# Optimization experiments

Hardware: AMD Instinct MI355X
Metric: run time of the kernel (lower is better)

## Reference

```python
"""Hybrid decoder layer with two parallel causal token mixers on one RMS-normalised input.
Branch A: dilated sliding-window attention (LongNet-style mixture of dilations (128,1),(512,4),(2048,16)) with a shared T5 relative-position bias.
Branch B: chunkwise-parallel mLSTM matrix memory (xLSTM).
Both branches come from one combined input projection, each has a SiLU gate path, each is projected to D_MODEL,
merged by per-channel sigmoid gates, then one output projection, residual add, final RMSNorm.
Input x: (BATCH, SEQ, D_MODEL) float32. Output: (BATCH, SEQ, D_MODEL).
"""
import math
import jax
import jax.numpy as jnp
from jax import lax

D_MODEL = 1024
BATCH = 8
SEQ = 4096
DEPTH = 1

A_HEADS = 16
A_HEAD_DIM = 64
A_WIDTH = A_HEADS * A_HEAD_DIM
DILATED_PATTERNS = ((128, 1), (512, 4), (2048, 16))
N_BUCKETS = 32
MAX_EXACT = N_BUCKETS // 2
MAX_DISTANCE = 2048
M_HEADS = 4
M_WIDTH = 2 * D_MODEL
M_HEAD_DIM = M_WIDTH // M_HEADS
CONV_K = 4
QKV_BLOCK = 4
CHUNK = 64
EPS = 1e-6
N_IN = 4 * A_WIDTH + 3 * M_WIDTH + 2 * D_MODEL
SPLIT_POINTS = (A_WIDTH, 2 * A_WIDTH, 3 * A_WIDTH, 4 * A_WIDTH, 4 * A_WIDTH + M_WIDTH, 4 * A_WIDTH + 2 * M_WIDTH, 4 * A_WIDTH + 3 * M_WIDTH)


def rmsnorm(x, g):
    xf = x.astype(jnp.float32)
    y = xf * lax.rsqrt(jnp.mean(xf * xf, axis=-1, keepdims=True) + EPS)
    return (y * g.astype(jnp.float32)).astype(x.dtype)


def t5_bucket(dist):
    large = MAX_EXACT + (jnp.log(jnp.maximum(dist, MAX_EXACT).astype(jnp.float32) / MAX_EXACT)
                         / math.log(MAX_DISTANCE / MAX_EXACT) * (N_BUCKETS - MAX_EXACT)).astype(jnp.int32)
    return jnp.where(dist < MAX_EXACT, dist, jnp.minimum(large, N_BUCKETS - 1))


def dilated_band_attention(q, k, v, rel_bias, window, dilation):
    '''Query t attends to t, t-d, t-2d, ..., t-window. Keys are gathered by stride d
    (residue-major reshape), giving a band of window//d steps on each stride-d subsequence.
    Returns per-position output (B,S,H,dh), row max (B,S,H) and softmax denominator (B,S,H).'''
    B, S, H, dh = q.shape
    band = window // dilation
    span = band * dilation
    s_pad = -(-S // span) * span
    L = s_pad // dilation
    nb = L // band

    def to_blocks(t):
        t = jnp.pad(t, ((0, 0), (0, s_pad - S), (0, 0), (0, 0)))
        t = t.reshape(B, L, dilation, H, dh).transpose(0, 2, 3, 1, 4)
        return t.reshape(B, dilation, H, nb, band, dh)

    def with_prev(t):
        prev = jnp.pad(t, ((0, 0), (0, 0), (0, 0), (1, 0), (0, 0), (0, 0)))[:, :, :, :-1]
        return jnp.concatenate([prev, t], axis=4)

    qb = to_blocks(q)
    kc = with_prev(to_blocks(k))
    vc = with_prev(to_blocks(v))
    logits = jnp.einsum('brhnqc,brhnkc->brhnqk', qb, kc, preferred_element_type=jnp.float32) * (dh ** -0.5)
    qi = jnp.arange(band)[:, None]
    kj = jnp.arange(2 * band)[None, :]
    delta = qi + band - kj
    bias = rel_bias.astype(jnp.float32)[t5_bucket(jnp.clip(delta, 0, band) * dilation)]
    bias = jnp.transpose(bias, (2, 0, 1))[:, None]
    key_pos = jnp.arange(nb)[:, None, None] * band + kj[None] - band
    valid = (delta >= 0) & (delta <= band) & (key_pos >= 0)
    logits = jnp.where(valid, logits + bias, -jnp.inf)
    m = jnp.max(logits, axis=-1)
    p = jnp.exp(logits - m[..., None])
    s = jnp.sum(p, axis=-1)
    o = jnp.einsum('brhnqk,brhnkc->brhnqc', p, vc.astype(jnp.float32)) / s[..., None]

    def from_blocks(t):
        t = t.reshape((B, dilation, H, L) + t.shape[5:])
        t = jnp.moveaxis(t, 3, 1)
        return t.reshape((B, s_pad, H) + t.shape[4:])[:, :S]

    return from_blocks(o), from_blocks(m), from_blocks(s)


def dilated_attention(q, k, v, rel_bias):
    B, S, H, dh = q.shape
    outs = [dilated_band_attention(q, k, v, rel_bias, w, d) for (w, d) in DILATED_PATTERNS]
    o = jnp.stack([t[0] for t in outs])
    m = jnp.stack([t[1] for t in outs])
    s = jnp.stack([t[2] for t in outs])
    wgt = jnp.exp(m - jnp.max(m, axis=0, keepdims=True)) * s
    out = jnp.sum(wgt[..., None] * o, axis=0) / jnp.sum(wgt, axis=0)[..., None]
    return out.reshape(B, S, H * dh)


def causal_depthwise_conv(x, w, b):
    S = x.shape[1]
    xp = jnp.pad(x, ((0, 0), (CONV_K - 1, 0), (0, 0)))
    y = b
    for tap in range(CONV_K):
        y = y + xp[:, tap:tap + S] * w[tap]
    return y


def block_diag_proj(x, w):
    B, S, C = x.shape
    return jnp.einsum('bsgi,gio->bsgo', x.reshape(B, S, C // QKV_BLOCK, QKV_BLOCK), w).reshape(B, S, C)


def mlstm_chunkwise(q, k, v, li, lf):
    '''Stabilised mLSTM: C_t = f_t C_{t-1} + i_t v_t k_t^T, n_t = f_t n_{t-1} + i_t k_t,
    h_t = (C_t q_t) / max(|n_t . q_t|, 1), i_t = exp(li_t), f_t = exp(lf_t), running-max stabiliser m.
    q, k, v: (B,S,H,dh); li, lf: (B,S,H). Returns (B,S,H,dh) float32.'''
    B, S, H, dh = q.shape
    nc = S // CHUNK

    def chunks(t):
        t = t.astype(jnp.float32).reshape((B, nc, CHUNK, H) + t.shape[3:])
        return jnp.moveaxis(jnp.moveaxis(t, 1, 0), 3, 2)

    qc, kc, vc = chunks(q), chunks(k) * (dh ** -0.5), chunks(v)
    lic, lfc = chunks(li), chunks(lf)
    tril = jnp.tril(jnp.ones((CHUNK, CHUNK), dtype=bool))

    def step(carry, xs):
        C, n, m = carry
        qt, kt, vt, it, ft = xs
        b = jnp.cumsum(ft, axis=-1)
        g = b[..., -1]
        D = jnp.where(tril, b[..., :, None] - b[..., None, :] + it[..., None, :], -jnp.inf)
        inter = b + m[..., None]
        m_t = jnp.maximum(inter, jnp.max(D, axis=-1))
        qk = jnp.einsum('bhtd,bhsd->bhts', qt, kt) * jnp.exp(D - m_t[..., None])
        w_inter = jnp.exp(inter - m_t)
        num = w_inter[..., None] * jnp.einsum('bhtd,bhde->bhte', qt, C) + jnp.einsum('bhts,bhse->bhte', qk, vt)
        den = w_inter * jnp.einsum('bhtd,bhd->bht', qt, n) + jnp.sum(qk, axis=-1)
        h = num / jnp.maximum(jnp.abs(den), jnp.exp(-m_t))[..., None]
        to_end = g[..., None] - b + it
        m_new = jnp.maximum(g + m, jnp.max(to_end, axis=-1))
        w_s = jnp.exp(to_end - m_new[..., None])
        decay = jnp.exp(g + m - m_new)
        C_new = decay[..., None, None] * C + jnp.einsum('bhsd,bhse->bhde', kt * w_s[..., None], vt)
        n_new = decay[..., None] * n + jnp.einsum('bhs,bhsd->bhd', w_s, kt)
        return (C_new, n_new, m_new), h

    init = (jnp.zeros((B, H, dh, dh), jnp.float32), jnp.zeros((B, H, dh), jnp.float32), jnp.zeros((B, H), jnp.float32))
    _, h = lax.scan(step, init, (qc, kc, vc, lic, lfc))
    return jnp.transpose(h, (1, 0, 3, 2, 4)).reshape(B, S, H, dh)


def mlstm_branch(x_m, z_m, o_m, conv_w, conv_b, wq, wk, wv, w_if, b_if, head_norm_g, skip):
    B, S, _ = x_m.shape
    x_c = jax.nn.silu(causal_depthwise_conv(x_m, conv_w, conv_b))
    q = block_diag_proj(x_c, wq)
    k = block_diag_proj(x_c, wk)
    v = block_diag_proj(x_m, wv)
    gate_pre = (jnp.concatenate([q, k, v], axis=-1) @ w_if + b_if).astype(jnp.float32)
    li = gate_pre[..., :M_HEADS]
    lf = jax.nn.log_sigmoid(gate_pre[..., M_HEADS:])
    heads = lambda t: t.reshape(B, S, M_HEADS, M_HEAD_DIM)
    h = mlstm_chunkwise(heads(q), heads(k), heads(v), li, lf)
    h = jax.nn.sigmoid(heads(o_m).astype(jnp.float32)) * h
    mu = jnp.mean(h, axis=-1, keepdims=True)
    var = jnp.mean(jnp.square(h - mu), axis=-1, keepdims=True)
    h = (h - mu) * lax.rsqrt(var + EPS) * head_norm_g.astype(jnp.float32).reshape(M_HEADS, M_HEAD_DIM)
    h = h.reshape(B, S, M_WIDTH) + skip * x_c
    return h * jax.nn.silu(z_m)


def setup_inputs(seed: int = 0) -> dict:
    key = jax.random.key(seed)
    ks = jax.random.split(key, 20)
    nrm = lambda k, shape, scale: jax.random.normal(k, shape, jnp.float32) * scale
    n_blocks = M_WIDTH // QKV_BLOCK
    x = nrm(ks[0], (BATCH, SEQ, D_MODEL), 1.0)
    norm_in_g = 1.0 + nrm(ks[1], (DEPTH, D_MODEL), 0.02)
    w_in = nrm(ks[2], (DEPTH, D_MODEL, N_IN), D_MODEL ** -0.5)
    gate_b = nrm(ks[3], (DEPTH, 2 * D_MODEL), 0.01)
    conv_w = nrm(ks[4], (DEPTH, CONV_K, M_WIDTH), CONV_K ** -0.5)
    conv_b = nrm(ks[5], (DEPTH, M_WIDTH), 0.01)
    wq_m = nrm(ks[6], (DEPTH, n_blocks, QKV_BLOCK, QKV_BLOCK), QKV_BLOCK ** -0.5)
    wk_m = nrm(ks[7], (DEPTH, n_blocks, QKV_BLOCK, QKV_BLOCK), QKV_BLOCK ** -0.5)
    wv_m = nrm(ks[8], (DEPTH, n_blocks, QKV_BLOCK, QKV_BLOCK), QKV_BLOCK ** -0.5)
    w_if = nrm(ks[9], (DEPTH, 3 * M_WIDTH, 2 * M_HEADS), (3 * M_WIDTH) ** -0.5)
    b_if = jnp.concatenate([nrm(ks[10], (DEPTH, M_HEADS), 0.1),
                            jnp.linspace(3.0, 6.0, M_HEADS)[None] + nrm(ks[11], (DEPTH, M_HEADS), 0.01)], axis=-1)
    head_norm_g = 1.0 + nrm(ks[12], (DEPTH, M_WIDTH), 0.02)
    skip_m = 1.0 + nrm(ks[13], (DEPTH, M_WIDTH), 0.02)
    w_pa = nrm(ks[14], (DEPTH, A_WIDTH, D_MODEL), A_WIDTH ** -0.5)
    w_pb = nrm(ks[15], (DEPTH, M_WIDTH, D_MODEL), M_WIDTH ** -0.5)
    w_out = nrm(ks[16], (DEPTH, D_MODEL, D_MODEL), D_MODEL ** -0.5)
    rel_bias = nrm(ks[17], (N_BUCKETS, A_HEADS), 0.3)
    norm_out_g = 1.0 + nrm(ks[18], (D_MODEL,), 0.02)
    return {'x': x, 'norm_in_g': norm_in_g, 'w_in': w_in, 'gate_b': gate_b, 'conv_w': conv_w, 'conv_b': conv_b,
            'wq_m': wq_m, 'wk_m': wk_m, 'wv_m': wv_m, 'w_if': w_if, 'b_if': b_if, 'head_norm_g': head_norm_g,
            'skip_m': skip_m, 'w_pa': w_pa, 'w_pb': w_pb, 'w_out': w_out, 'rel_bias': rel_bias, 'norm_out_g': norm_out_g}


def reference(x, norm_in_g, w_in, gate_b, conv_w, conv_b, wq_m, wk_m, wv_m, w_if, b_if, head_norm_g,
              skip_m, w_pa, w_pb, w_out, rel_bias, norm_out_g):
    B, S, _ = x.shape
    h = x
    for layer in range(DEPTH):
        xn = rmsnorm(h, norm_in_g[layer])
        proj = xn @ w_in[layer]
        q_a, k_a, v_a, z_a, x_m, z_m, o_m, gates = jnp.split(proj, SPLIT_POINTS, axis=-1)
        to_heads = lambda t: t.reshape(B, S, A_HEADS, A_HEAD_DIM)
        y_a = dilated_attention(to_heads(q_a), to_heads(k_a), to_heads(v_a), rel_bias)
        y_a = (y_a * jax.nn.silu(z_a)) @ w_pa[layer]
        y_m = mlstm_branch(x_m, z_m, o_m, conv_w[layer], conv_b[layer], wq_m[layer], wk_m[layer], wv_m[layer],
                           w_if[layer], b_if[layer], head_norm_g[layer], skip_m[layer]) @ w_pb[layer]
        g = jax.nn.sigmoid(gates.astype(jnp.float32) + gate_b[layer])
        g_a, g_m = jnp.split(g, 2, axis=-1)
        merged = g_a * y_a + g_m * y_m
        h = h + (merged @ w_out[layer]).astype(h.dtype)
    return rmsnorm(h, norm_out_g)
```

## Files before the change

kernel.hip:

```cpp
#define MK_ONE_LAUNCH 1
#include <hip/hip_runtime.h>
#include <hip/hip_cooperative_groups.h>
#include <cstdio>
#include <cstdint>
namespace cg = cooperative_groups;
#define LAS __attribute__((address_space(3)))
#define GAS __attribute__((address_space(1)))
typedef unsigned short bf16;
typedef unsigned v4u __attribute__((ext_vector_type(4)));
typedef unsigned v2u __attribute__((ext_vector_type(2)));
typedef float f32x4 __attribute__((ext_vector_type(4)));
typedef float f32x16 __attribute__((ext_vector_type(16)));
typedef short bf16x8 __attribute__((ext_vector_type(8)));
typedef short s16x4 __attribute__((ext_vector_type(4)));
typedef float f32x2_t __attribute__((ext_vector_type(2)));
typedef __bf16 bf16x2_t __attribute__((ext_vector_type(2)));

constexpr int NWAVES = 8, NTHR = 512;
constexpr int BATCH = 8, SEQ = 4096, DM = 1024, MTOK = BATCH * SEQ;
constexpr int AH = 16, AHD = 64, AW = 1024;
constexpr int MH = 4, MHD = 512, MW = 2048;
constexpr int NIN = 12288;
constexpr int C_QA = 0, C_KA = 1024, C_VA = 2048, C_ZA = 3072, C_XM = 4096, C_ZM = 6144, C_OM = 8192, C_G = 10240;
constexpr int CHUNK = 64, NCHUNK = SEQ / CHUNK;
// ... 442 lines not shown
        unsigned xcp[4][4], xmp[4][4], qtp[4][4];
        float prev_xc[4], prev_q[4];
#pragma unroll
        for (int tl = 0; tl < 8; ++tl) {
            float xc[4], qt[4];
#pragma unroll
            for (int i = 0; i < 4; ++i) {
                float a = cb[i];
#pragma unroll
                for (int tap = 0; tap < 4; ++tap) a += cw[tap][i] * xmv[tl + tap][i];
                xc[i] = siluf_(a);
            }
#pragma unroll
            for (int i2 = 0; i2 < 4; ++i2) qt[i2] = xc[0] * Gm[0][i2] + xc[1] * Gm[1][i2] + xc[2] * Gm[2][i2] + xc[3] * Gm[3][i2];
            if (tl & 1) {
#pragma unroll
                for (int i = 0; i < 4; ++i) { xcp[i][tl >> 1] = pk2(prev_xc[i], xc[i]); qtp[i][tl >> 1] = pk2(prev_q[i], qt[i]); xmp[i][tl >> 1] = pk2(xmv[tl + 2][i], xmv[tl + 3][i]); }
            } else {
#pragma unroll
                for (int i = 0; i < 4; ++i) { prev_xc[i] = xc[i]; prev_q[i] = qt[i]; }
            }
        }
#pragma unroll
        for (int i = 0; i < 4; ++i) {
            const int off = (4 * g6 + i) * TP + 16 * tp;
            *(LAS v4u*)(lds + XC_OFF + off) = (v4u){xcp[i][0], xcp[i][1], xcp[i][2], xcp[i][3]};
            *(LAS v4u*)(lds + XM_OFF + off) = (v4u){xmp[i][0], xmp[i][1], xmp[i][2], xmp[i][3]};
            *(LAS v4u*)(lds + QT_OFF + off) = (v4u){qtp[i][0], qtp[i][1], qtp[i][2], qtp[i][3]};
        }
        __syncthreads();
        {
            const size_t ibase = ((size_t)((b * 4 + h) * 64 + c) * 64 + 32 * hh) * 1024;
#pragma unroll
            for (int k = 0; k < 4; ++k) {
                const int id = tid + 512 * k, f = id >> 6, L = id & 63;
                const int row = 32 * (f >> 2) + (L & 31), colb = (16 * (f & 3) + 4 * (L >> 5)) * 2;
                const v2u k0 = *(const LAS v2u*)(lds + XC_OFF + row * TP + colb), k1 = *(const LAS v2u*)(lds + XC_OFF + row * TP + colb + 16);
                const v2u v0 = *(const LAS v2u*)(lds + XM_OFF + row * TP + colb), v1 = *(const LAS v2u*)(lds + XM_OFF + row * TP + colb + 16);
                *(v4u*)((char*)T.kimg + ibase + (size_t)id * 16) = (v4u){k0.x, k0.y, k1.x, k1.y};
                *(v4u*)((char*)T.vimg + ibase + (size_t)id * 16) = (v4u){v0.x, v0.y, v1.x, v1.y};
            }
#pragma unroll
            for (int k = 0; k < 4; ++k) {
                const int f = 4 * w + k, tt = f & 1, cb0 = 16 * (f >> 1) + 4 * hi + q4;
                const LAS unsigned char* pq = lds + QT_OFF + cb0 * TP + (32 * tt + 16 * gidx + 4 * p4) * 2;
                const s16x4 lo = tr_read(pq), hi4 = tr_read(pq + 8 * TP);
                *(bf16x8*)((char*)T.qimg + ibase + (size_t)f * 1024 + lane * 16) = cat8(lo, hi4);
            }
        }
#pragma unroll
        for (int ks = 0; ks < 8; ++ks) {
            const int crow0 = 128 * kh + 16 * ks + 8 * hi + q4;
            const LAS unsigned char* pa = lds + XC_OFF + crow0 * TP + (32 * si + 16 * gidx + 4 * p4) * 2;
            const LAS unsigned char* pb = lds + QT_OFF + crow0 * TP + (32 * ti + 16 * gidx + 4 * p4) * 2;
            const bf16x8 af = cat8(tr_read(pa), tr_read(pa + 4 * TP));
            const bf16x8 bfr = cat8(tr_read(pb), tr_read(pb + 4 * TP));
            sacc = MFMA32(af, bfr, sacc);
        }
#pragma unroll
        for (int ks = 0; ks < 4; ++ks) {
            const int crow1 = 64 * kq + 16 * ks + 8 * hi + q4;
            const LAS unsigned char* pc_ = lds + XC_OFF + crow1 * TP + (32 * ti + 16 * gidx + 4 * p4) * 2;
            const LAS unsigned char* pm_ = lds + XM_OFF + crow1 * TP + (32 * ti + 16 * gidx + 4 * p4) * 2;
            const bf16x8 ac = cat8(tr_read(pc_), tr_read(pc_ + 4 * TP));
            const bf16x8 am = cat8(tr_read(pm_), tr_read(pm_ + 4 * TP));
            const int c0 = 512 * h + 256 * hh + 64 * kq + 16 * ks + 8 * hi;
            const bf16x8 bc = *(const bf16x8*)(T.WcT + (l31 & 7) * 2048 + c0);
            const bf16x8 bm = *(const bf16x8*)(T.WmT + (l31 & 7) * 2048 + c0);
            gacc = MFMA32(ac, bc, gacc);
            gacc = MFMA32(am, bm, gacc);
        }
    }
    if (l31 < 8) {
#pragma unroll
        for (int r = 0; r < 16; ++r) ((LAS float*)(lds + GRED_OFF))[(kq * 64 + 32 * ti + crow(r, hi)) * 8 + l31] = gacc[r];
    }
    __syncthreads();
    if (kh == 1) {
#pragma unroll
        for (int g4 = 0; g4 < 4; ++g4) *(LAS f32x4*)(lds + RED_OFF + ((w & 3) * 4 + g4) * 1024 + lane * 16) = (f32x4){sacc[4 * g4], sacc[4 * g4 + 1], sacc[4 * g4 + 2], sacc[4 * g4 + 3]};
    }
    __syncthreads();
    { const LAS float* gr = (const LAS float*)(lds + GRED_OFF);
      T.gp[((size_t)h * MTOK + tok0) * 8 + tid] = gr[tid] + gr[512 + tid] + gr[1024 + tid] + gr[1536 + tid]; }
    if (kh == 0) {
        float tot[16];
#pragma unroll
        for (int g4 = 0; g4 < 4; ++g4) {
            const f32x4 o = *(const LAS f32x4*)(lds + RED_OFF + ((w & 3) * 4 + g4) * 1024 + lane * 16);
            tot[4 * g4] = sacc[4 * g4] + o[0]; tot[4 * g4 + 1] = sacc[4 * g4 + 1] + o[1]; tot[4 * g4 + 2] = sacc[4 * g4 + 2] + o[2]; tot[4 * g4 + 3] = sacc[4 * g4 + 3] + o[3];
        }
        char* sp = (char*)T.S + (size_t)((b * 4 + h) * 64 + c) * 8192;
#pragma unroll
        for (int kk = 0; kk < 2; ++kk)
            *(bf16x8*)(sp + ((2 * si + kk) * 2 + ti) * 1024 + lane * 16) = pack8(tot[8 * kk], tot[8 * kk + 1], tot[8 * kk + 2], tot[8 * kk + 3], tot[8 * kk + 4], tot[8 * kk + 5], tot[8 * kk + 6], tot[8 * kk + 7]);
    }
    __syncthreads();
}
DI void phase(LAS unsigned char* lds, const Tensors& T, int G, int blk, int wv) {
    for (int u = blk; u < BATCH * NCHUNK * MH; u += G) unit(lds, T, u, wv);
}
}
namespace mscan {
constexpr int P_OFF = 0;
constexpr int V_OFF = 131072;
constexpr int DEN_OFF = V_OFF + 16384;
constexpr int NS_OFF = DEN_OFF + 4096;
constexpr int NSB_OFF = NS_OFF + 2048;
constexpr int TMP_OFF = NSB_OFF + 1024, SCW_OFF = TMP_OFF + 128, LDS_BYTES = SCW_OFF + 8 * 640;
static_assert(LDS_BYTES <= 163840 - 16, "scan LDS");
struct Tensors { const bf16* q; const bf16* k; const bf16* v; const bf16* S; const float* gp; const float* bif; float* scal; bf16* hm; };

DI float logsigmoid_(float x) { return fminf(x, 0.f) - log1pf(__expf(-fabsf(x))); }
DI void unpack8(bf16x8 f, float (&o)[8]) {
    const v4u u = __builtin_bit_cast(v4u, f);
    o[0] = bflo(u.x); o[1] = bfhi(u.x); o[2] = bflo(u.y); o[3] = bfhi(u.y); o[4] = bflo(u.z); o[5] = bfhi(u.z); o[6] = bflo(u.w); o[7] = bfhi(u.w);
}

DI void unit(LAS unsigned char* lds, const Tensors& T, int bh, int es, int tid_in) {
    const int tid_ = wg_tid_local(tid_in);
    const int tid = tid_, lane = tid & 63, l31 = lane & 31, hi = lane >> 5, wid = __builtin_amdgcn_readfirstlane(tid >> 6);
    const int b = bh >> 2, h = bh & 3;
    LAS float* sTmp = (LAS float*)(lds + TMP_OFF);
    float* scal = T.scal + (size_t)bh * 3 * SEQ;
    {
        float li[8], cs[8];
        const float bi = T.bif[h], bf_ = T.bif[4 + h];
        float run = 0.f;
        const float* gpb = T.gp + (size_t)b * SEQ * 8 + h;
        const unsigned toff = (unsigned)tid * 64u;
#pragma unroll
        for (int k = 0; k < 8; ++k) { li[k] = bi; cs[k] = bf_; }
#pragma unroll
        for (int hh = 0; hh < 4; ++hh) {
            const float* p = gpb + (size_t)hh * MTOK * 8;
#pragma unroll
            for (int k = 0; k < 8; ++k) { li[k] += p[toff + k * 8]; cs[k] += p[toff + k * 8 + 4]; }
        }
#pragma unroll
        for (int k = 0; k < 8; ++k) { run += logsigmoid_(cs[k]); cs[k] = run; }
        float inc = run;
#pragma unroll
        for (int o = 1; o < 64; o <<= 1) { const float t = bperm(inc, lane >= o ? lane - o : lane); if (lane >= o) inc += t; }
        if (lane == 63) sTmp[wid] = inc;
        __syncthreads();
        float base = inc - run;
        for (int w2 = 0; w2 < wid; ++w2) base += sTmp[w2];
        __syncthreads();
        float av[8], mloc = -3.0e38f, cm[8];
#pragma unroll
        for (int k = 0; k < 8; ++k) { cs[k] += base; av[k] = li[k] - cs[k]; mloc = fmaxf(mloc, av[k]); cm[k] = mloc; }
        float minc = mloc;
#pragma unroll
        for (int o = 1; o < 64; o <<= 1) { const float t = bperm(minc, lane >= o ? lane - o : lane); if (lane >= o) minc = fmaxf(minc, t); }
        if (lane == 63) sTmp[wid] = minc;
        __syncthreads();
        float mbase = bperm(minc, lane > 0 ? lane - 1 : 0); if (lane == 0) mbase = -3.0e38f;
        for (int w2 = 0; w2 < wid; ++w2) mbase = fmaxf(mbase, sTmp[w2]);
#pragma unroll
        for (int k = 0; k < 8; ++k) {
            const float Mt = fmaxf(mbase, cm[k]);
            scal[0 * SEQ + 8 * tid + k] = av[k]; scal[1 * SEQ + 8 * tid + k] = Mt; scal[2 * SEQ + 8 * tid + k] = __expf(-(cs[k] + Mt));
        }
        ((LAS float*)(lds + NS_OFF))[tid] = 0.f; ((LAS unsigned short*)(lds + NSB_OFF))[tid] = 0;
        __threadfence();
        __syncthreads();
    }
    f32x16 cst[2][2];
#pragma unroll
    for (int id = 0; id < 2; ++id)
#pragma unroll
        for (int ie = 0; ie < 2; ++ie) cst[id][ie] = (f32x16){};
    const char* qb = (const char*)T.q + (size_t)bh * NCHUNK * 65536 + (size_t)wid * 8192;
    const char* kb = (const char*)T.k + (size_t)bh * NCHUNK * 65536 + (size_t)wid * 8192;
    const char* vb = (const char*)T.v + (size_t)bh * NCHUNK * 65536 + (size_t)es * 8192 + (size_t)wid * 1024;
    const char* sb = (const char*)T.S + (size_t)bh * NCHUNK * 8192 + (size_t)(wid & 3) * 2048;
    const unsigned loff = (unsigned)lane * 16u;
    const float* sa = scal; const float* sm = scal + SEQ; const float* sthr = scal + 2 * SEQ;
    bf16* hg = T.hm + (size_t)b * SEQ * 2048 + 512 * h + 64 * es;
    int zv = 0; asm volatile("" : "+v"(zv));
    float Mc = sm[zv];
    LAS float* sca = (LAS float*)(lds + SCW_OFF) + wid * 160;
    LAS float* nsw = (LAS float*)(lds + NS_OFF) + 64 * wid; LAS unsigned short* nsb = (LAS unsigned short*)(lds + NSB_OFF) + 64 * wid;
    bf16x8 fb[16]; bf16x8 sf[2]; bf16x8 vnext;
    float a_l, m_l, thr_l;
#pragma unroll
    for (int g = 0; g < 8; ++g) fb[g] = *(const bf16x8*)(qb + g * 1024 + loff);
#pragma unroll
    for (int g = 0; g < 8; ++g) fb[8 + g] = *(const bf16x8*)(kb + ((g & 1) * 4 + (g >> 1)) * 1024 + loff);
    sf[0] = *(const bf16x8*)(sb + loff); sf[1] = *(const bf16x8*)(sb + 1024 + loff);
    *(LAS bf16x8*)(lds + V_OFF + wid * 1024 + lane * 16) = *(const bf16x8*)(vb + loff);
    a_l = sa[lane]; m_l = sm[lane]; thr_l = sthr[lane];
    __syncthreads();
#pragma unroll 1
    for (int c = 0; c < NCHUNK; ++c) {
        const int cur = c & 1;
        LAS float* denp = (LAS float*)(lds + DEN_OFF) + cur * 512;
        LAS unsigned char* pbuf = lds + P_OFF + cur * 65536;
        const LAS unsigned char* vcur = lds + V_OFF + cur * 8192; LAS unsigned char* vnxt = lds + V_OFF + (cur ^ 1) * 8192;
        const int cn = (c + 1 < NCHUNK) ? c + 1 : c;
        const char* qn_ = qb + (size_t)cn * 65536; const char* kn_ = kb + (size_t)cn * 65536; const char* sn_ = sb + (size_t)cn * 8192;
        vnext = *(const bf16x8*)(vb + (size_t)cn * 65536 + loff);
        const float Mc2 = bperm(m_l, 63 + zv);
        const float Mt0 = bperm(m_l, l31), Mt1 = bperm(m_l, 32 + l31);
        const float thr0 = bperm(thr_l, l31), thr1 = bperm(thr_l, 32 + l31);
        { const float cwl = __expf(a_l - Mc2); sca[lane] = a_l; sca[64 + lane] = cwl; ((LAS unsigned short*)(sca + 128))[lane] = (unsigned short)(pk2(cwl, 0.f) & 0xffffu); }
        a_l = sa[64 * cn + lane]; m_l = sm[64 * cn + lane]; thr_l = sthr[64 * cn + lane];
        const int ksw = wid & 3, iew = wid >> 2;
        bf16x8 pf[2]; float psum[2];
        {
            const f32x4 aown0 = *(const LAS f32x4*)(sca + 16 * ksw + 4 * hi), aown1 = *(const LAS f32x4*)(sca + 16 * ksw + 8 + 4 * hi);
            const float aw[8] = {aown0[0], aown0[1], aown0[2], aown0[3], aown1[0], aown1[1], aown1[2], aown1[3]};
#pragma unroll
            for (int tt = 0; tt < 2; ++tt) {
                const int t = 32 * tt + l31; const float Mt = tt ? Mt1 : Mt0;
                float sv[8]; unpack8(sf[tt], sv);
                float pw[8]; float ps = 0.f;
#pragma unroll
                for (int j = 0; j < 8; ++j) { const int s = 16 * ksw + 8 * (j >> 2) + 4 * hi + (j & 3); pw[j] = (s <= t) ? sv[j] * __expf(aw[j] - Mt) : 0.f; ps += pw[j]; }
                pf[tt] = pack8(pw[0], pw[1], pw[2], pw[3], pw[4], pw[5], pw[6], pw[7]);
                psum[tt] = ps;
            }
            sf[0] = *(const bf16x8*)(sn_ + loff); sf[1] = *(const bf16x8*)(sn_ + 1024 + loff);
        }
        const float rs0 = __expf(Mc - Mt0), rs1 = __expf(Mc - Mt1);
#pragma unroll
        for (int ie = 0; ie < 2; ++ie) {
            f32x16 ao[2]; ao[0] = (f32x16){}; ao[1] = (f32x16){};
            float qn[2] = {0.f, 0.f};
#pragma unroll
            for (int id = 0; id < 2; ++id)
#pragma unroll
                for (int s = 0; s < 2; ++s) {
                    const int g0 = (id * 2 + s) * 2;
                    const bf16x8 cb = pack8(cst[id][ie][8 * s + 0], cst[id][ie][8 * s + 1], cst[id][ie][8 * s + 2], cst[id][ie][8 * s + 3], cst[id][ie][8 * s + 4], cst[id][ie][8 * s + 5], cst[id][ie][8 * s + 6], cst[id][ie][8 * s + 7]);
                    ao[0] = MFMA32(cb, fb[g0], ao[0]);
                    ao[1] = MFMA32(cb, fb[g0 + 1], ao[1]);
                    if (ie == 0) {
                        const v2u n0 = *(const LAS v2u*)(nsb + 32 * id + 16 * s + 4 * hi), n1 = *(const LAS v2u*)(nsb + 32 * id + 16 * s + 8 + 4 * hi);
#pragma unroll
                        for (int tt = 0; tt < 2; ++tt) {
                            const v4u qv = __builtin_bit_cast(v4u, fb[g0 + tt]);
                            float q_ = qn[tt];
                            q_ = dot2bf(qv.x, n0.x, q_); q_ = dot2bf(qv.y, n0.y, q_); q_ = dot2bf(qv.z, n1.x, q_); q_ = dot2bf(qv.w, n1.y, q_);
                            qn[tt] = q_;
                        }
                    } else {
                        fb[g0] = *(const bf16x8*)(qn_ + g0 * 1024 + loff);
                        fb[g0 + 1] = *(const bf16x8*)(qn_ + (g0 + 1) * 1024 + loff);
                    }
                    __builtin_amdgcn_sched_barrier(0);
                }
            if (ie == 0) {
                float d0 = rs0 * qn[0] + (wid < 4 ? psum[0] : 0.f), d1 = rs1 * qn[1] + (wid < 4 ? psum[1] : 0.f);
                d0 += bperm(d0, lane ^ 32); d1 += bperm(d1, lane ^ 32);
                if (hi == 0) { denp[wid * 64 + l31] = d0; denp[wid * 64 + 32 + l31] = d1; }
            }
#pragma unroll
            for (int r = 0; r < 16; ++r) { ao[0][r] *= rs0; ao[1][r] *= rs1; }
            if (ie == iew) {
                const bf16x8 vown = *(const LAS bf16x8*)(vcur + (iew * 4 + ksw) * 1024 + lane * 16);
                ao[0] = MFMA32(vown, pf[0], ao[0]); ao[1] = MFMA32(vown, pf[1], ao[1]);
            }
#pragma unroll
            for (int tt = 0; tt < 2; ++tt)
#pragma unroll
                for (int g4 = 0; g4 < 4; ++g4) {
                    v2u pw_; pw_.x = pk2(ao[tt][4 * g4], ao[tt][4 * g4 + 1]); pw_.y = pk2(ao[tt][4 * g4 + 2], ao[tt][4 * g4 + 3]);
                    *(LAS v2u*)(pbuf + ((((wid * 2 + ie) * 2 + tt) * 4 + g4) * 512) + lane * 8) = pw_;
                }
        }
        const float decay = __expf(Mc - Mc2);
#pragma unroll
        for (int id = 0; id < 2; ++id)
#pragma unroll
            for (int ie = 0; ie < 2; ++ie)
#pragma unroll
                for (int r = 0; r < 16; ++r) cst[id][ie][r] *= decay;
        float nacc[2] = {0.f, 0.f};
#pragma unroll
        for (int ks = 0; ks < 4; ++ks) {
            const f32x4 c0 = *(const LAS f32x4*)(sca + 64 + 16 * ks + 4 * hi), c1 = *(const LAS f32x4*)(sca + 64 + 16 * ks + 8 + 4 * hi);
            const float cw[8] = {c0[0], c0[1], c0[2], c0[3], c1[0], c1[1], c1[2], c1[3]};
            const v2u cwb0 = *(const LAS v2u*)((const LAS unsigned short*)(sca + 128) + 16 * ks + 4 * hi), cwb1 = *(const LAS v2u*)((const LAS unsigned short*)(sca + 128) + 16 * ks + 8 + 4 * hi);
            bf16x8 vw[2];
#pragma unroll
            for (int ie = 0; ie < 2; ++ie) {
                float vv[8]; unpack8(*(const LAS bf16x8*)(vcur + (ie * 4 + ks) * 1024 + lane * 16), vv);
                vw[ie] = pack8(vv[0] * cw[0], vv[1] * cw[1], vv[2] * cw[2], vv[3] * cw[3], vv[4] * cw[4], vv[5] * cw[5], vv[6] * cw[6], vv[7] * cw[7]);
            }
#pragma unroll
            for (int id = 0; id < 2; ++id) {
                const int g = 8 + ks * 2 + id;
                cst[id][0] = MFMA32(fb[g], vw[0], cst[id][0]);
                cst[id][1] = MFMA32(fb[g], vw[1], cst[id][1]);
                {
                    const v4u kv = __builtin_bit_cast(v4u, fb[g]);
                    float na = nacc[id];
                    na = dot2bf(kv.x, cwb0.x, na); na = dot2bf(kv.y, cwb0.y, na); na = dot2bf(kv.z, cwb1.x, na); na = dot2bf(kv.w, cwb1.y, na);
                    nacc[id] = na;
                }
                fb[g] = *(const bf16x8*)(kn_ + (id * 4 + ks) * 1024 + loff);
            }
            __builtin_amdgcn_sched_barrier(0);
        }
#pragma unroll
        for (int id = 0; id < 2; ++id) {
            float v = nacc[id]; v += bperm(v, lane ^ 32);
            if (hi == 0) { const float nv = decay * nsw[32 * id + l31] + v; nsw[32 * id + l31] = nv; nsb[32 * id + l31] = (unsigned short)(pk2(nv, 0.f) & 0xffffu); }
        }
        *(LAS bf16x8*)(vnxt + wid * 1024 + lane * 16) = vnext;
        __syncthreads();
#pragma unroll
        for (int tt = 0; tt < 2; ++tt) {
            float nm[4] = {0.f, 0.f, 0.f, 0.f};
#pragma unroll
            for (int src = 0; src < 8; ++src) {
                const v2u pv = *(const LAS v2u*)(pbuf + ((((src * 2 + iew) * 2 + tt) * 4 + ksw) * 512) + lane * 8);
                nm[0] += bflo(pv.x); nm[1] += bfhi(pv.x); nm[2] += bflo(pv.y); nm[3] += bfhi(pv.y);
            }
            const int t = 32 * tt + l31;
            float den = 0.f;
#pragma unroll
            for (int src = 0; src < 8; ++src) den += denp[src * 64 + t];
            const float dn = fmaxf(fabsf(den), tt ? thr1 : thr0);
            const float inv = 1.0f / dn;
            v2u wv; wv.x = pk2(nm[0] * inv, nm[1] * inv); wv.y = pk2(nm[2] * inv, nm[3] * inv);
            *(v2u*)(hg + (size_t)(64 * c + t) * 2048 + 32 * iew + 8 * ksw + 4 * hi) = wv;
        }
        Mc = Mc2;
    }
    __syncthreads();
}
DI void phase(LAS unsigned char* lds, const Tensors& T, int G, int blk, int wv) {
#pragma unroll 1
    for (int u = blk; u < 256; u += G) {
        const int xcd = u & 7, j = u >> 3;
        unit(lds, T, xcd * 4 + (j >> 3), j & 7, wv);
    }
}
}
namespace mpost {
constexpr int GSTR = 576;
constexpr int XC_OFF = 0, WV_OFF = 128 * GSTR, LDS_BYTES = WV_OFF + 128 * 64;
struct Tensors { bf16* hm; const bf16* om; const bf16* kimg; const float* wv; const float* hng; const float* skip; };

DI void unit(LAS unsigned char* lds, const Tensors& T, int u, int tid_in) {
    const int tid_ = wg_tid_local(tid_in);
    const int tid = tid_;
    const int h = u & 3, c = (u >> 2) & 63, b = u >> 8;
#pragma unroll
    for (int k = 0; k < 2; ++k) {
        const int id = tid + 512 * k, pb = id & 7, g = id >> 3, ks = pb >> 1, hi_ = pb & 1;
        const char* src = (const char*)T.kimg + ((size_t)((b * 4 + h) * 64 + c) * 64 + (g >> 3) * 4 + ks) * 1024 + (4 * (g & 7) + 32 * hi_) * 16;
        const v4u r0 = *(const v4u*)(src), r1 = *(const v4u*)(src + 16), r2 = *(const v4u*)(src + 32), r3 = *(const v4u*)(src + 48);
        const unsigned a0[4] = {r0.x, r0.y, r0.z, r0.w}, a1[4] = {r1.x, r1.y, r1.z, r1.w}, a2[4] = {r2.x, r2.y, r2.z, r2.w}, a3[4] = {r3.x, r3.y, r3.z, r3.w};
#pragma unroll
        for (int m = 0; m < 4; ++m) {
            const int tok = 16 * ks + 8 * (m >> 1) + 4 * hi_ + 2 * (m & 1);
            v2u e0, e1;
            e0.x = (a0[m] & 0xffffu) | (a1[m] << 16); e0.y = (a2[m] & 0xffffu) | (a3[m] << 16);
            e1.x = (a0[m] >> 16) | (a1[m] & 0xffff0000u); e1.y = (a2[m] >> 16) | (a3[m] & 0xffff0000u);
            *(LAS v2u*)(lds + XC_OFF + g * GSTR + tok * 8) = e0;
            *(LAS v2u*)(lds + XC_OFF + g * GSTR + (tok + 1) * 8) = e1;
        }
    }
    *(LAS f32x4*)(lds + WV_OFF + tid * 16) = *(const f32x4*)(T.wv + (size_t)(128 * h) * 16 + tid * 4);
    __syncthreads();
    const int t5 = tid >> 4, seg = tid & 15;
#pragma unroll 1
    for (int pass = 0; pass < 2; ++pass) {
        const int t = t5 + 32 * pass;
        const size_t rowu = ((size_t)b * SEQ + 64 * c + 32 * pass) * 2048 + 512 * h;
        char* hmb = (char*)(T.hm + rowu); const char* omb = (const char*)(T.om + rowu);
        const char* gnb = (const char*)(T.hng + 512 * h); const char* skb = (const char*)(T.skip + 512 * h);
        const unsigned voff = (unsigned)(t5 * 4096 + seg * 8), soff = (unsigned)(seg * 16);
        float uv[32];
        float sum = 0.f;
#pragma unroll
        for (int k = 0; k < 8; ++k) {
            const int gi = seg + 16 * k;
            const v2u hx = *(const v2u*)(hmb + voff + k * 128);
            const v2u og = *(const v2u*)(omb + voff + k * 128);
            const float hv[4] = {bflo(hx.x), bfhi(hx.x), bflo(hx.y), bfhi(hx.y)};
            const float ov[4] = {bflo(og.x), bfhi(og.x), bflo(og.y), bfhi(og.y)};
            const LAS f32x4* wp = (const LAS f32x4*)(lds + WV_OFF + gi * 64);
            const f32x4 w0 = wp[0], w1 = wp[1], w2 = wp[2], w3 = wp[3];
#pragma unroll
            for (int o = 0; o < 4; ++o) {
                const float v = hv[0] * w0[o] + hv[1] * w1[o] + hv[2] * w2[o] + hv[3] * w3[o];
                const float x = v * ov[o];
                uv[4 * k + o] = x; sum += x;
            }
            if (k & 1) __builtin_amdgcn_sched_barrier(0);
        }
        sum += __shfl_xor(sum, 1); sum += __shfl_xor(sum, 2); sum += __shfl_xor(sum, 4); sum += __shfl_xor(sum, 8);
        const float mean = sum * (1.0f / 512.0f);
        float sq = 0.f;
#pragma unroll
        for (int i = 0; i < 32; ++i) { const float d = uv[i] - mean; sq += d * d; }
        sq += __shfl_xor(sq, 1); sq += __shfl_xor(sq, 2); sq += __shfl_xor(sq, 4); sq += __shfl_xor(sq, 8);
        const float rstd = 1.0f / sqrtf(sq * (1.0f / 512.0f) + EPS);
#pragma unroll
        for (int k = 0; k < 8; ++k) {
            const int gi = seg + 16 * k;
            const f32x4 gn = *(const f32x4*)(gnb + soff + k * 256), sk = *(const f32x4*)(skb + soff + k * 256);
            const v2u xc = *(const LAS v2u*)(lds + XC_OFF + gi * GSTR + t * 8);
            const float xv[4] = {bflo(xc.x), bfhi(xc.x), bflo(xc.y), bfhi(xc.y)};
            float r[4];
#pragma unroll
            for (int o = 0; o < 4; ++o) r[o] = (uv[4 * k + o] - mean) * rstd * gn[o] + sk[o] * xv[o];
            v2u wv; wv.x = pk2(r[0], r[1]); wv.y = pk2(r[2], r[3]);
            *(v2u*)(hmb + voff + k * 128) = wv;
        }
    }
    __syncthreads();
}
DI void phase(LAS unsigned char* lds, const Tensors& T, int G, int blk, int wv) {
    for (int u = blk; u < BATCH * NCHUNK * MH; u += G) unit(lds, T, u, wv);
}
}
// ... 117 lines not shown
        __builtin_amdgcn_s_waitcnt(0);
        unsigned nloc = b.st[0], nx = b.st[1];
        if (nloc == 0u) { xcd_barrier_complete(bar, b.x, nloc, nx); b.st[0] = nloc; b.st[1] = nx; }
        const unsigned old = xb_add(&bar[XB_XSUB(b.x)], 1u);
        const unsigned gen = old / nloc;
        if (old + 1u == (gen + 1u) * nloc) {
            __builtin_amdgcn_fence(__ATOMIC_RELEASE, "agent");
            asm volatile("s_waitcnt vmcnt(0)" ::: "memory");
            const unsigned og = xb_add(&bar[XB_TOP], 1u);
            const unsigned tg = og / nx;
            if (og + 1u == (tg + 1u) * nx) xb_add(&bar[XB_TOPGEN], 1u);
            else XB_SPIN(xb_ld(&bar[XB_TOPGEN]) == tg, bar);
            __builtin_amdgcn_fence(__ATOMIC_ACQUIRE, "agent");
            xb_add(&bar[XB_XGEN(b.x)], 1u);
            asm volatile("s_waitcnt vmcnt(0)" ::: "memory");
        } else {
            XB_SPIN(xb_ld(&bar[XB_XGEN(b.x)]) == gen, bar);
            __builtin_amdgcn_fence(__ATOMIC_ACQUIRE, "agent");
            asm volatile("s_waitcnt vmcnt(0)" ::: "memory");
        }
    }
    __syncthreads();
}

DI void grid_sync_(int tid) {
    asm volatile("s_waitcnt vmcnt(0) lgkmcnt(0)" ::: "memory");
    __builtin_amdgcn_fence(__ATOMIC_RELEASE, "workgroup");
    __builtin_amdgcn_s_barrier();
    if (tid == 0) {
        __builtin_amdgcn_fence(__ATOMIC_ACQUIRE, "workgroup");
        __builtin_amdgcn_fence(__ATOMIC_RELEASE, "agent");
        const __attribute__((address_space(4))) char* ia = (const __attribute__((address_space(4))) char*)__builtin_amdgcn_implicitarg_ptr();
        const unsigned long long p = *(const __attribute__((address_space(4))) unsigned long long*)(ia + 88);
        unsigned* bar = (unsigned*)(p + 32);
        const unsigned nwg = *(const unsigned*)(p + 40);
        const unsigned old = __hip_atomic_fetch_add(bar, 1u, __ATOMIC_RELAXED, __HIP_MEMORY_SCOPE_AGENT);
        if ((old & 0xffffu) == nwg - 1u) (void)__hip_atomic_fetch_add(bar, 65536u - nwg, __ATOMIC_RELAXED, __HIP_MEMORY_SCOPE_AGENT);
        const unsigned gen = old & 0xffff0000u;
        while ((__hip_atomic_load(bar, __ATOMIC_RELAXED, __HIP_MEMORY_SCOPE_AGENT) & 0xffff0000u) == gen) __builtin_amdgcn_s_sleep(1);
        __builtin_amdgcn_fence(__ATOMIC_ACQUIRE, "agent");
        __builtin_amdgcn_fence(__ATOMIC_RELEASE, "workgroup");
    }
    __builtin_amdgcn_s_barrier();
    __builtin_amdgcn_fence(__ATOMIC_ACQUIRE, "workgroup");
}

__global__ void __launch_bounds__(NTHR) mk_fwd(Args a) {
    extern __shared__ __attribute__((aligned(16))) unsigned char lds_raw[];
    LAS unsigned char* lds = (LAS unsigned char*)lds_raw;
    const int G = gridDim.x, blk = blockIdx.x;
    const int wv = __builtin_amdgcn_readfirstlane(threadIdx.x >> 6);
    volatile LAS unsigned* bst = (volatile LAS unsigned*)(lds + XB_LDS_OFF);
    if (wg_tid_local(wv) < 4) bst[wg_tid_local(wv)] = 0u;
    __syncthreads();
    (void)xcd_barrier_post((unsigned*)(a.ws + WS_CTL) + 1024, bst, wg_tid_local(wv));
#define XBAR() do { XcdBarrier xb_; xb_.bar = (unsigned*)(a.ws + WS_CTL) + 1024; xb_.x = xb_xcc_id(); xb_.st = (volatile LAS unsigned*)(lds + XB_LDS_OFF); xcd_barrier(xb_, wg_tid_local(wv)); } while (0)
    unsigned char* ws = a.ws;
    const int lo = a.ph_lo, hi = a.ph_hi;
    bf16* XN = (bf16*)(ws + WS_XN); bf16* WIN = (bf16*)(ws + WS_WIN);
#ifndef PH_MASK
#define PH_MASK 0x7fff
#endif
#define IN(k) (((PH_MASK >> (k)) & 1) && lo <= (k) && (k) < hi)
#ifndef REP_MASK
#define REP_MASK 0
#endif
#define REPEAT(k, body) do { body; if ((REP_MASK >> (k)) & 1) { XBAR(); body; } } while (0)
#define SEAM(k) do { if (IN(k) && IN((k) + 1)) { if (lo < 0) grid_sync_(wg_tid_local(wv)); XBAR(); } } while (0)
#define GEMM_PHASE(EPI, E, Aop, Bop, NN, KK) do { pg8::Gemm g{(const pg8::bf16_t*)(Aop), (const pg8::bf16_t*)(Bop), MTOK, (NN), (KK)}; pg8::StaticOrder S; S.init(MTOK, (NN), G, blk); \
        pg8::gemm_phase<EPI, pg8::StaticOrder, true, true>(lds, g, S, E, wg_tid_local(wv)); } while (0)

    if (IN(0)) { REPEAT(0, prologue(a, lds, G, blk, wv)); } SEAM(0);
    if (IN(1)) {
        pg8::EpiXM E{(bf16*)(ws + WS_R0), (bf16*)(ws + WS_HALO)};
        REPEAT(1, GEMM_PHASE(pg8::EpiXM, E, XN, WIN + (size_t)C_XM * DM, MW, DM));
    } SEAM(1);
    if (IN(2)) {
        const float* tab = (const float*)(ws + WS_TAB);
        mpre::Tensors T{(const bf16*)(ws + WS_R0), (const bf16*)(ws + WS_HALO), (bf16*)(ws + WS_R1), (bf16*)a.out, (bf16*)(ws + WS_R2), (float*)(ws + WS_GP), (bf16*)(ws + WS_S), a.in[4], a.in[5], (const bf16*)(tab + TAB_WC), (const bf16*)(tab + TAB_WM), tab + TAB_G};
        REPEAT(2, mpre::phase(lds, T, G, blk, wv));
    } SEAM(2);
    if (IN(3)) {
        mscan::Tensors T{(const bf16*)(ws + WS_R2), (const bf16*)(ws + WS_R1), (const bf16*)a.out, (const bf16*)(ws + WS_S), (const float*)(ws + WS_GP), a.in[10], (float*)(ws + WS_SCAL), (bf16*)(ws + WS_R0)};
        REPEAT(3, mscan::phase(lds, T, G, blk, wv));
    } SEAM(3);
    if (IN(4)) {
        pg8::EpiSig E{(bf16*)(ws + WS_R2), MW, nullptr};
        REPEAT(4, GEMM_PHASE(pg8::EpiSig, E, XN, WIN + (size_t)C_OM * DM, MW, DM));
    } SEAM(4);
    if (IN(5)) {
        mpost::Tensors T{(bf16*)(ws + WS_R0), (const bf16*)(ws + WS_R2), (const bf16*)(ws + WS_R1), a.in[8], a.in[11], a.in[12]};
        mpost::phase(lds, T, G, blk, wv);
    } SEAM(5);
    if (IN(6)) {
        pg8::EpiZM E{(bf16*)(ws + WS_R0)};
        GEMM_PHASE(pg8::EpiZM, E, XN, WIN + (size_t)C_ZM * DM, MW, DM);
    } SEAM(6);
    if (IN(7)) {
        pg8::EpiQKV E{(bf16*)(ws + WS_QA), (size_t)(WS_KA - WS_QA) / 2};
        REPEAT(7, GEMM_PHASE(pg8::EpiQKV, E, XN, WIN + (size_t)C_QA * DM, 3 * AW, DM));
    } SEAM(7);
    if (IN(8)) {
        att::Tensors T{(const bf16*)(ws + WS_QA), (const bf16*)(ws + WS_KA), (const bf16*)(ws + WS_VA), (bf16*)(ws + WS_O1), (bf16*)a.out, (float*)(ws + WS_ST), (const float*)(ws + WS_TAB) + TAB_BIAS};
        REPEAT(8, att::phase(lds, T, G, blk, wv));
    } SEAM(8);
    if (IN(9)) {
        pg8::EpiZA E{(const bf16*)(ws + WS_O1), (const bf16*)a.out, (const bf16*)a.out + (size_t)MTOK * AW, (const float*)(ws + WS_ST), (bf16*)(ws + WS_A1)};
        REPEAT(9, GEMM_PHASE(pg8::EpiZA, E, XN, WIN + (size_t)C_ZA * DM, AW, DM));
    } SEAM(9);
    if (IN(10)) {
        pg8::EpiSig E{(bf16*)(ws + WS_G), 2 * DM, a.in[3]};
        REPEAT(10, GEMM_PHASE(pg8::EpiSig, E, XN, WIN + (size_t)C_G * DM, 2 * DM, DM));
    } SEAM(10);
    if (IN(11)) {
        pg8::EpiYA E{(bf16*)(ws + WS_G)};
        GEMM_PHASE(pg8::EpiYA, E, ws + WS_A1, ws + WS_WPA, DM, AW);
    } SEAM(11);
    if (IN(12)) {
        pg8::EpiYM E{(const bf16*)(ws + WS_G), (bf16*)(ws + WS_MRG)};
        REPEAT(12, GEMM_PHASE(pg8::EpiYM, E, ws + WS_R0, ws + WS_WPB, DM, MW));
    } SEAM(12);
    if (IN(13)) {
        pg8::EpiOut E{a.in[0], a.out};
        REPEAT(13, GEMM_PHASE(pg8::EpiOut, E, ws + WS_MRG, ws + WS_WOUT, DM, DM));
    } SEAM(13);
#ifdef EXTRA_SYNCS
    if (IN(13) && IN(14)) { for (int i = 0; i < EXTRA_SYNCS; ++i) XBAR(); }
#endif
    if (IN(14)) {
        const int lane = wg_tid_local(wv) & 63, wave = wv;
        for (int m = blk * NWAVES + wave; m < MTOK; m += G * NWAVES) rms_row_inplace(a.out + (size_t)m * DM, a.in[17], lane);
    }
#undef IN
#undef SEAM
#undef GEMM_PHASE
}

#ifndef MK_ONE_LAUNCH
#define MK_ONE_LAUNCH 0
#endif
extern "C" void kernel_launch(void* const* d_in, const int* in_sizes, int n_in, void* d_out, int out_size, void* d_ws, size_t ws_size, hipStream_t stream) {
    static int grid = 0;
    if (grid == 0) {
        if (n_in != 18 || in_sizes[0] != MTOK * DM || out_size != MTOK * DM || ws_size < WS_END) { fprintf(stderr, "kernel_launch: unexpected shapes (n_in %d, ws %zu)\n", n_in, ws_size); grid = -1; return; }
        int dev = 0, cus = 0, per_cu = 0;
        (void)hipGetDevice(&dev); (void)hipDeviceGetAttribute(&cus, hipDeviceAttributeMultiprocessorCount, dev);
        if (hipFuncSetAttribute((const void*)mk_fwd, hipFuncAttributeMaxDynamicSharedMemorySize, LDS_TOTAL) != hipSuccess) { fprintf(stderr, "kernel_launch: hipFuncSetAttribute failed\n"); grid = -1; return; }
        if (hipOccupancyMaxActiveBlocksPerMultiprocessor(&per_cu, (const void*)mk_fwd, NTHR, LDS_TOTAL) != hipSuccess || per_cu < 1) { fprintf(stderr, "kernel_launch: occupancy query says %d\n", per_cu); per_cu = 1; }
        (void)hipGetLastError();
        grid = cus * (per_cu > 1 ? 1 : per_cu);
    }
    if (grid < 0) return;
    if (hipMemsetAsync((char*)d_ws + WS_CTL, 0, 65536, stream) != hipSuccess) { fprintf(stderr, "kernel_launch: hipMemsetAsync failed\n"); return; }
    Args a{};
    for (int i = 0; i < 18; ++i) a.in[i] = (const float*)d_in[i];
    a.out = (float*)d_out; a.ws = (unsigned char*)d_ws;
#if MK_ONE_LAUNCH
    a.ph_lo = 0; a.ph_hi = N_PHASES;
    void* args[] = {&a};
    hipError_t e = hipLaunchCooperativeKernel((const void*)mk_fwd, dim3(grid), dim3(NTHR), args, LDS_TOTAL, stream);
    if (e != hipSuccess) fprintf(stderr, "cooperative launch failed: %s (grid %d)\n", hipGetErrorString(e), grid);
#else
    for (int p = 0; p < N_PHASES; ++p) {
        a.ph_lo = p; a.ph_hi = p + 1;
        hipLaunchKernelGGL(mk_fwd, dim3(grid), dim3(NTHR), LDS_TOTAL, stream, a);
    }
#endif
// ... 2 lines not shown
```

Baseline: 2.378 ms.

## Transpose gate-preactivation layout and pre-scale V in mLSTM scan staging

Changes the gp gate-preactivation buffer to a [head][gate][token] layout so the scan prologue can use vectorized f32x4 loads instead of strided scalar loads. V is now scaled by the chunk decay weights once while it is staged into LDS, instead of being re-multiplied inside the state-update loop, and the own-V operand is kept in registers. The scan is templated so that probe variants (skipping MFMAs, loads, stores or syncs) can be compiled under SCAN_PROBE, and scheduling barriers plus asm register pins are added. This trades extra LDS scratch and register pressure for less VALU work in the inner loop.

Result: no change. 2.342 ms (-1.5%).

```diff
diff --git a/kernel.hip b/kernel.hip
--- a/kernel.hip
+++ b/kernel.hip
@@ -548,7 +548,7 @@
     }
     __syncthreads();
     { const LAS float* gr = (const LAS float*)(lds + GRED_OFF);
-      T.gp[((size_t)h * MTOK + tok0) * 8 + tid] = gr[tid] + gr[512 + tid] + gr[1024 + tid] + gr[1536 + tid]; }
+      T.gp[((size_t)h * 8 + (tid & 7)) * MTOK + tok0 + (tid >> 3)] = gr[tid] + gr[512 + tid] + gr[1024 + tid] + gr[1536 + tid]; }
     if (kh == 0) {
         float tot[16];
 #pragma unroll
@@ -573,7 +573,7 @@
 constexpr int DEN_OFF = V_OFF + 16384;
 constexpr int NS_OFF = DEN_OFF + 4096;
 constexpr int NSB_OFF = NS_OFF + 2048;
-constexpr int TMP_OFF = NSB_OFF + 1024, SCW_OFF = TMP_OFF + 128, LDS_BYTES = SCW_OFF + 8 * 640;
+constexpr int TMP_OFF = NSB_OFF + 1024, SCW_OFF = TMP_OFF + 128, LDS_BYTES = SCW_OFF + 8 * 896;
 static_assert(LDS_BYTES <= 163840 - 16, "scan LDS");
 struct Tensors { const bf16* q; const bf16* k; const bf16* v; const bf16* S; const float* gp; const float* bif; float* scal; bf16* hm; };
 
@@ -583,7 +583,7 @@
     o[0] = bflo(u.x); o[1] = bfhi(u.x); o[2] = bflo(u.y); o[3] = bfhi(u.y); o[4] = bflo(u.z); o[5] = bfhi(u.z); o[6] = bflo(u.w); o[7] = bfhi(u.w);
 }
 
-DI void unit(LAS unsigned char* lds, const Tensors& T, int bh, int es, int tid_in) {
+template <int VAR> DI void unit(LAS unsigned char* lds, const Tensors& T, int bh, int es, int tid_in) {
     const int tid_ = wg_tid_local(tid_in);
     const int tid = tid_, lane = tid & 63, l31 = lane & 31, hi = lane >> 5, wid = __builtin_amdgcn_readfirstlane(tid >> 6);
     const int b = bh >> 2, h = bh & 3;
@@ -593,15 +593,16 @@
         float li[8], cs[8];
         const float bi = T.bif[h], bf_ = T.bif[4 + h];
         float run = 0.f;
-        const float* gpb = T.gp + (size_t)b * SEQ * 8 + h;
-        const unsigned toff = (unsigned)tid * 64u;
+        const float* gpb = T.gp + (size_t)b * SEQ;
+        const unsigned toff = (unsigned)tid * 8u;
 #pragma unroll
         for (int k = 0; k < 8; ++k) { li[k] = bi; cs[k] = bf_; }
 #pragma unroll
         for (int hh = 0; hh < 4; ++hh) {
-            const float* p = gpb + (size_t)hh * MTOK * 8;
-#pragma unroll
-            for (int k = 0; k < 8; ++k) { li[k] += p[toff + k * 8]; cs[k] += p[toff + k * 8 + 4]; }
+            const float* pi = gpb + ((size_t)hh * 8 + h) * MTOK; const float* pf_ = gpb + ((size_t)hh * 8 + 4 + h) * MTOK;
+            const f32x4 i0 = *(const f32x4*)(pi + toff), i1 = *(const f32x4*)(pi + toff + 4), f0 = *(const f32x4*)(pf_ + toff), f1 = *(const f32x4*)(pf_ + toff + 4);
+#pragma unroll
+            for (int k = 0; k < 4; ++k) { li[k] += i0[k]; li[4 + k] += i1[k]; cs[k] += f0[k]; cs[4 + k] += f1[k]; }
         }
 #pragma unroll
         for (int k = 0; k < 8; ++k) { run += logsigmoid_(cs[k]); cs[k] = run; }
@@ -632,6 +633,7 @@
         __threadfence();
         __syncthreads();
     }
+#define MFMAV(a_, b_, c_) (VAR == 3 ? (c_) : MFMA32((a_), (b_), (c_)))
     f32x16 cst[2][2];
 #pragma unroll
     for (int id = 0; id < 2; ++id)
@@ -646,7 +648,7 @@
     bf16* hg = T.hm + (size_t)b * SEQ * 2048 + 512 * h + 64 * es;
     int zv = 0; asm volatile("" : "+v"(zv));
     float Mc = sm[zv];
-    LAS float* sca = (LAS float*)(lds + SCW_OFF) + wid * 160;
+    LAS float* sca = (LAS float*)(lds + SCW_OFF) + wid * 224;
     LAS float* nsw = (LAS float*)(lds + NS_OFF) + 64 * wid; LAS unsigned short* nsb = (LAS unsigned short*)(lds + NSB_OFF) + 64 * wid;
     bf16x8 fb[16]; bf16x8 sf[2]; bf16x8 vnext;
     float a_l, m_l, thr_l;
@@ -655,8 +657,18 @@
 #pragma unroll
     for (int g = 0; g < 8; ++g) fb[8 + g] = *(const bf16x8*)(kb + ((g & 1) * 4 + (g >> 1)) * 1024 + loff);
     sf[0] = *(const bf16x8*)(sb + loff); sf[1] = *(const bf16x8*)(sb + 1024 + loff);
-    *(LAS bf16x8*)(lds + V_OFF + wid * 1024 + lane * 16) = *(const bf16x8*)(vb + loff);
+    vnext = *(const bf16x8*)(vb + loff);
     a_l = sa[lane]; m_l = sm[lane]; thr_l = sthr[lane];
+    const int ksw = wid & 3, iew = wid >> 2;
+#define STAGE_VW(dst_) do { const float mend_ = bperm(m_l, 63 + zv); sca[160 + lane] = __expf(a_l - mend_); \
+        const f32x4 w0_ = *(const LAS f32x4*)(sca + 160 + 16 * ksw + 4 * hi), w1_ = *(const LAS f32x4*)(sca + 160 + 16 * ksw + 8 + 4 * hi); \
+        float vv_[8]; unpack8(vnext, vv_); \
+        *(LAS bf16x8*)((dst_) + wid * 1024 + lane * 16) = pack8(vv_[0] * w0_[0], vv_[1] * w0_[1], vv_[2] * w0_[2], vv_[3] * w0_[3], vv_[4] * w1_[0], vv_[5] * w1_[1], vv_[6] * w1_[2], vv_[7] * w1_[3]); } while (0)
+    STAGE_VW(lds + V_OFF);
+    bf16x8 vown = vnext;
+    asm volatile("" :: "v"(a_l), "v"(m_l), "v"(thr_l), "v"(sf[0]), "v"(sf[1]));
+#pragma unroll
+    for (int g = 0; g < 16; ++g) asm volatile("" :: "v"(fb[g]));
     __syncthreads();
 #pragma unroll 1
     for (int c = 0; c < NCHUNK; ++c) {
@@ -672,7 +684,6 @@
         const float thr0 = bperm(thr_l, l31), thr1 = bperm(thr_l, 32 + l31);
         { const float cwl = __expf(a_l - Mc2); sca[lane] = a_l; sca[64 + lane] = cwl; ((LAS unsigned short*)(sca + 128))[lane] = (unsigned short)(pk2(cwl, 0.f) & 0xffffu); }
         a_l = sa[64 * cn + lane]; m_l = sm[64 * cn + lane]; thr_l = sthr[64 * cn + lane];
-        const int ksw = wid & 3, iew = wid >> 2;
         bf16x8 pf[2]; float psum[2];
         {
             const f32x4 aown0 = *(const LAS f32x4*)(sca + 16 * ksw + 4 * hi), aown1 = *(const LAS f32x4*)(sca + 16 * ksw + 8 + 4 * hi);
@@ -700,8 +711,8 @@
                 for (int s = 0; s < 2; ++s) {
                     const int g0 = (id * 2 + s) * 2;
                     const bf16x8 cb = pack8(cst[id][ie][8 * s + 0], cst[id][ie][8 * s + 1], cst[id][ie][8 * s + 2], cst[id][ie][8 * s + 3], cst[id][ie][8 * s + 4], cst[id][ie][8 * s + 5], cst[id][ie][8 * s + 6], cst[id][ie][8 * s + 7]);
-                    ao[0] = MFMA32(cb, fb[g0], ao[0]);
-                    ao[1] = MFMA32(cb, fb[g0 + 1], ao[1]);
+                    ao[0] = MFMAV(cb, fb[g0], ao[0]);
+                    ao[1] = MFMAV(cb, fb[g0 + 1], ao[1]);
                     if (ie == 0) {
                         const v2u n0 = *(const LAS v2u*)(nsb + 32 * id + 16 * s + 4 * hi), n1 = *(const LAS v2u*)(nsb + 32 * id + 16 * s + 8 + 4 * hi);
 #pragma unroll
@@ -709,11 +720,13 @@
                             const v4u qv = __builtin_bit_cast(v4u, fb[g0 + tt]);
                             float q_ = qn[tt];
                             q_ = dot2bf(qv.x, n0.x, q_); q_ = dot2bf(qv.y, n0.y, q_); q_ = dot2bf(qv.z, n1.x, q_); q_ = dot2bf(qv.w, n1.y, q_);
+                            asm volatile("" : "+v"(q_));
                             qn[tt] = q_;
                         }
                     } else {
-                        fb[g0] = *(const bf16x8*)(qn_ + g0 * 1024 + loff);
-                        fb[g0 + 1] = *(const bf16x8*)(qn_ + (g0 + 1) * 1024 + loff);
+                        __builtin_amdgcn_sched_barrier(0);
+                        if (VAR != 2) { fb[g0] = *(const bf16x8*)(qn_ + g0 * 1024 + loff);
+                        fb[g0 + 1] = *(const bf16x8*)(qn_ + (g0 + 1) * 1024 + loff); }
                     }
                     __builtin_amdgcn_sched_barrier(0);
                 }
@@ -725,8 +738,7 @@
 #pragma unroll
             for (int r = 0; r < 16; ++r) { ao[0][r] *= rs0; ao[1][r] *= rs1; }
             if (ie == iew) {
-                const bf16x8 vown = *(const LAS bf16x8*)(vcur + (iew * 4 + ksw) * 1024 + lane * 16);
-                ao[0] = MFMA32(vown, pf[0], ao[0]); ao[1] = MFMA32(vown, pf[1], ao[1]);
+                ao[0] = MFMAV(vown, pf[0], ao[0]); ao[1] = MFMAV(vown, pf[1], ao[1]);
             }
 #pragma unroll
             for (int tt = 0; tt < 2; ++tt)
@@ -746,27 +758,23 @@
         float nacc[2] = {0.f, 0.f};
 #pragma unroll
         for (int ks = 0; ks < 4; ++ks) {
-            const f32x4 c0 = *(const LAS f32x4*)(sca + 64 + 16 * ks + 4 * hi), c1 = *(const LAS f32x4*)(sca + 64 + 16 * ks + 8 + 4 * hi);
-            const float cw[8] = {c0[0], c0[1], c0[2], c0[3], c1[0], c1[1], c1[2], c1[3]};
             const v2u cwb0 = *(const LAS v2u*)((const LAS unsigned short*)(sca + 128) + 16 * ks + 4 * hi), cwb1 = *(const LAS v2u*)((const LAS unsigned short*)(sca + 128) + 16 * ks + 8 + 4 * hi);
             bf16x8 vw[2];
-#pragma unroll
-            for (int ie = 0; ie < 2; ++ie) {
-                float vv[8]; unpack8(*(const LAS bf16x8*)(vcur + (ie * 4 + ks) * 1024 + lane * 16), vv);
-                vw[ie] = pack8(vv[0] * cw[0], vv[1] * cw[1], vv[2] * cw[2], vv[3] * cw[3], vv[4] * cw[4], vv[5] * cw[5], vv[6] * cw[6], vv[7] * cw[7]);
-            }
+            vw[0] = *(const LAS bf16x8*)(vcur + (0 * 4 + ks) * 1024 + lane * 16); vw[1] = *(const LAS bf16x8*)(vcur + (1 * 4 + ks) * 1024 + lane * 16);
 #pragma unroll
             for (int id = 0; id < 2; ++id) {
                 const int g = 8 + ks * 2 + id;
-                cst[id][0] = MFMA32(fb[g], vw[0], cst[id][0]);
-                cst[id][1] = MFMA32(fb[g], vw[1], cst[id][1]);
+                cst[id][0] = MFMAV(fb[g], vw[0], cst[id][0]);
+                cst[id][1] = MFMAV(fb[g], vw[1], cst[id][1]);
                 {
                     const v4u kv = __builtin_bit_cast(v4u, fb[g]);
                     float na = nacc[id];
                     na = dot2bf(kv.x, cwb0.x, na); na = dot2bf(kv.y, cwb0.y, na); na = dot2bf(kv.z, cwb1.x, na); na = dot2bf(kv.w, cwb1.y, na);
+                    asm volatile("" : "+v"(na));
                     nacc[id] = na;
                 }
-                fb[g] = *(const bf16x8*)(kn_ + (id * 4 + ks) * 1024 + loff);
+                __builtin_amdgcn_sched_barrier(0);
+                if (VAR != 2) fb[g] = *(const bf16x8*)(kn_ + (id * 4 + ks) * 1024 + loff);
             }
             __builtin_amdgcn_sched_barrier(0);
         }
@@ -775,8 +783,9 @@
             float v = nacc[id]; v += bperm(v, lane ^ 32);
             if (hi == 0) { const float nv = decay * nsw[32 * id + l31] + v; nsw[32 * id + l31] = nv; nsb[32 * id + l31] = (unsigned short)(pk2(nv, 0.f) & 0xffffu); }
         }
-        *(LAS bf16x8*)(vnxt + wid * 1024 + lane * 16) = vnext;
-        __syncthreads();
+        STAGE_VW(vnxt);
+        vown = vnext;
+        if (VAR != 4) __syncthreads();
 #pragma unroll
         for (int tt = 0; tt < 2; ++tt) {
             float nm[4] = {0.f, 0.f, 0.f, 0.f};
@@ -792,17 +801,19 @@
             const float dn = fmaxf(fabsf(den), tt ? thr1 : thr0);
             const float inv = 1.0f / dn;
             v2u wv; wv.x = pk2(nm[0] * inv, nm[1] * inv); wv.y = pk2(nm[2] * inv, nm[3] * inv);
-            *(v2u*)(hg + (size_t)(64 * c + t) * 2048 + 32 * iew + 8 * ksw + 4 * hi) = wv;
+            if (VAR == 0 || (VAR != 0 && wv.x == 0x12345678u && wv.y == 0x9abcdef0u)) *(v2u*)(hg + (size_t)(64 * c + t) * 2048 + 32 * iew + 8 * ksw + 4 * hi) = wv;
         }
         Mc = Mc2;
     }
     __syncthreads();
 }
-DI void phase(LAS unsigned char* lds, const Tensors& T, int G, int blk, int wv) {
+#undef MFMAV
+#undef STAGE_VW
+template <int VAR> DI void phase(LAS unsigned char* lds, const Tensors& T, int G, int blk, int wv) {
 #pragma unroll 1
     for (int u = blk; u < 256; u += G) {
         const int xcd = u & 7, j = u >> 3;
-        unit(lds, T, xcd * 4 + (j >> 3), j & 7, wv);
+        unit<VAR>(lds, T, xcd * 4 + (j >> 3), j & 7, wv);
     }
 }
 }
@@ -1086,7 +1097,10 @@
     } SEAM(2);
     if (IN(3)) {
         mscan::Tensors T{(const bf16*)(ws + WS_R2), (const bf16*)(ws + WS_R1), (const bf16*)a.out, (const bf16*)(ws + WS_S), (const float*)(ws + WS_GP), a.in[10], (float*)(ws + WS_SCAL), (bf16*)(ws + WS_R0)};
-        REPEAT(3, mscan::phase(lds, T, G, blk, wv));
+        mscan::phase<0>(lds, T, G, blk, wv);
+#ifdef SCAN_PROBE
+        XBAR(); mscan::phase<SCAN_PROBE>(lds, T, G, blk, wv);
+#endif
     } SEAM(3);
     if (IN(4)) {
         pg8::EpiSig E{(bf16*)(ws + WS_R2), MW, nullptr};
```
